# Kernel tuning notes

Measured on AMD Instinct MI355X. Metric: run time of the kernel, lower is better.

## Reference

```python
"""Hybrid parallel-head-group backbone block for a diffusion / flow-matching generator.

Inputs:
  x      (BATCH, SEQ, D_MODEL)      noisy latent tokens (flattened grid, row = t // GRID_W, col = t % GRID_W)
  c      (BATCH, D_MODEL)           per-sample conditioning vector (timestep + pooled condition)
  ctx    (BATCH, CTX_LEN, D_MODEL)  context tokens (un-noised prefix, no grid / no position)
  c_ctx  (D_MODEL,)                 learned constant conditioning vector for context tokens
  plus per-layer weights stacked over DEPTH on the leading axis.
Output:
  (BATCH, SEQ, D_MODEL) latent stream after DEPTH layers and a final RMSNorm.

Each layer: adaLN-modulated RMSNorm -> ONE combined input projection whose columns are
partitioned into three parallel head groups (multi-head latent attention with 2-D axial
decoupled rotary key | Conformer convolution module | chunked gMLP spatial gating unit),
group outputs concatenated -> ONE output projection -> gated residual; then
adaLN-modulated RMSNorm -> squared-ReLU MLP -> gated residual. Context tokens share all
weights, are modulated by c_ctx, and only read context; latent tokens read latent + context.
"""
import jax, jax.numpy as jnp
from jax import lax

D_MODEL = 1024
BATCH = 8
SEQ = 8192
DEPTH = 4

CTX_LEN = 256
GRID_W = 64
D_MIX = D_MODEL
MLA_HEADS = 8
MLA_NOPE = 64
MLA_ROPE = 32
MLA_V = 64
MLA_Q_RANK = 384
MLA_KV_RANK = 256
MLA_OUT = MLA_HEADS * MLA_V
ATTN_SCALE = (MLA_NOPE + MLA_ROPE) ** -0.5
Q_BLOCK = 128
ROPE_BASE = 10000.0
CONV_CH = 256
CONV_WIDTH = 31
SGU_HEADS = 4
SGU_HEAD_DIM = 64
SGU_CH = SGU_HEADS * SGU_HEAD_DIM
CHUNK = 128
D_FF = 4 * D_MODEL
EPS = 1e-6
IN_Q = MLA_Q_RANK
IN_KV = MLA_KV_RANK
IN_KR = MLA_ROPE
IN_CONV = 2 * CONV_CH
IN_SGU = 2 * SGU_CH
D_IN = IN_Q + IN_KV + IN_KR + IN_CONV + IN_SGU
IN_SPLITS = (IN_Q, IN_Q + IN_KV, IN_Q + IN_KV + IN_KR, IN_Q + IN_KV + IN_KR + IN_CONV)


def rmsnorm(x, g):
    xf = x.astype(jnp.float32)
    y = xf * lax.rsqrt(jnp.mean(xf * xf, -1, keepdims=True) + EPS)
    return (y * g.astype(jnp.float32)).astype(x.dtype)


def layernorm(x, g, b):
    xf = x.astype(jnp.float32)
    mu = jnp.mean(xf, -1, keepdims=True)
    var = jnp.mean(jnp.square(xf - mu), -1, keepdims=True)
    y = (xf - mu) * lax.rsqrt(var + EPS) * g.astype(jnp.float32) + b.astype(jnp.float32)
    return y.astype(x.dtype)


def modulate(h, shift, scale):
    return h * (1 + scale) + shift


def _rot(x, pos):
    n = x.shape[-1] // 2
    inv = 1.0 / (ROPE_BASE ** (jnp.arange(n, dtype=jnp.float32) / n))
    ang = pos.astype(jnp.float32)[:, None] * inv
    cos = jnp.cos(ang)[:, None, :]
    sin = jnp.sin(ang)[:, None, :]
    x1, x2 = x[..., :n], x[..., n:]
    return jnp.concatenate([x1 * cos - x2 * sin, x2 * cos + x1 * sin], -1).astype(x.dtype)


def rope_2d(x, row, col):
    h = x.shape[-1] // 2
    return jnp.concatenate([_rot(x[..., :h], row), _rot(x[..., h:], col)], -1)


def mla_q(z_q, qn_g, w_uq, row, col):
    b, l, _ = z_q.shape
    q = (rmsnorm(z_q, qn_g) @ w_uq).reshape(b, l, MLA_HEADS, MLA_NOPE + MLA_ROPE)
    q_nope, q_rope = q[..., :MLA_NOPE], q[..., MLA_NOPE:]
    if row is not None:
        q_rope = rope_2d(q_rope, row, col)
    return jnp.concatenate([q_nope, q_rope], -1)


def mla_kv(z_kv, z_kr, kvn_g, w_ukv, row, col):
    b, l, _ = z_kv.shape
    kv = (rmsnorm(z_kv, kvn_g) @ w_ukv).reshape(b, l, MLA_HEADS, MLA_NOPE + MLA_V)
    k_nope, v = kv[..., :MLA_NOPE], kv[..., MLA_NOPE:]
    k_rope = z_kr[:, :, None, :]
    if row is not None:
        k_rope = rope_2d(k_rope, row, col)
    k_rope = jnp.broadcast_to(k_rope, (b, l, MLA_HEADS, MLA_ROPE))
    return jnp.concatenate([k_nope, k_rope], -1), v


def attend(q, k, v):
    s = jnp.einsum('bqhd,bkhd->bhqk', q, k).astype(jnp.float32) * ATTN_SCALE
    p = jax.nn.softmax(s, axis=-1).astype(v.dtype)
    return jnp.einsum('bhqk,bkhd->bqhd', p, v)


def attend_blocked(q, k, v):
    b, l, h, dq = q.shape
    qb = q.reshape(b, l // Q_BLOCK, Q_BLOCK, h, dq).transpose(1, 0, 2, 3, 4)
    out = lax.map(lambda qi: attend(qi, k, v), qb)
    return out.transpose(1, 0, 2, 3, 4).reshape(b, l, h * v.shape[-1])


def conv_module(z, w, b, ln_g, ln_b):
    a, gate = jnp.split(z, 2, axis=-1)
    y = a * jax.nn.sigmoid(gate)
    y = lax.conv_general_dilated(
        y, w[:, None, :].astype(y.dtype), window_strides=(1,), padding='SAME',
        dimension_numbers=('NWC', 'WIO', 'NWC'), feature_group_count=CONV_CH) + b
    return jax.nn.silu(layernorm(y, ln_g, ln_b))


def sgu_module(z, ln_g, ln_b, w_s, b_s):
    z = jax.nn.gelu(z)
    u, v = jnp.split(z, 2, axis=-1)
    v = layernorm(v, ln_g, ln_b)
    bsz, l, _ = v.shape
    v = v.reshape(bsz, l // CHUNK, CHUNK, SGU_HEADS, SGU_HEAD_DIM)
    mixed = jnp.einsum('hpq,bnqhd->bnphd', w_s, v) + b_s.T[None, None, :, :, None]
    return u * mixed.reshape(bsz, l, SGU_CH)


def sq_relu_mlp(h, w1, w2):
    return jnp.square(jax.nn.relu(h @ w1)) @ w2


def setup_inputs(seed: int = 0) -> dict:
    key = jax.random.key(seed)
    ks = jax.random.split(key, 32)
    f32 = jnp.float32
    L = DEPTH

    def nrm(k, shape, scale):
        return jax.random.normal(k, shape, f32) * scale

    def gain(k, shape):
        return 1.0 + 0.05 * jax.random.normal(k, shape, f32)

    return {
        "x": nrm(ks[0], (BATCH, SEQ, D_MODEL), 1.0),
        "c": nrm(ks[1], (BATCH, D_MODEL), 1.0),
        "ctx": nrm(ks[2], (BATCH, CTX_LEN, D_MODEL), 1.0),
        "c_ctx": nrm(ks[3], (D_MODEL,), 1.0),
        "ada_w": nrm(ks[4], (L, D_MODEL, 6 * D_MODEL), 0.5 * D_MODEL ** -0.5),
        "ada_b": nrm(ks[5], (L, 6 * D_MODEL), 0.02),
        "norm1_g": gain(ks[6], (L, D_MODEL)),
        "norm2_g": gain(ks[7], (L, D_MODEL)),
        "w_in": nrm(ks[8], (L, D_MODEL, D_IN), D_MODEL ** -0.5),
        "q_norm_g": gain(ks[9], (L, MLA_Q_RANK)),
        "w_uq": nrm(ks[10], (L, MLA_Q_RANK, MLA_HEADS * (MLA_NOPE + MLA_ROPE)), MLA_Q_RANK ** -0.5),
        "kv_norm_g": gain(ks[11], (L, MLA_KV_RANK)),
        "w_ukv": nrm(ks[12], (L, MLA_KV_RANK, MLA_HEADS * (MLA_NOPE + MLA_V)), MLA_KV_RANK ** -0.5),
        "conv_w": nrm(ks[13], (L, CONV_WIDTH, CONV_CH), CONV_WIDTH ** -0.5),
        "conv_b": nrm(ks[14], (L, CONV_CH), 0.02),
        "conv_ln_g": gain(ks[15], (L, CONV_CH)),
        "conv_ln_b": nrm(ks[16], (L, CONV_CH), 0.02),
        "sgu_ln_g": gain(ks[17], (L, SGU_CH)),
        "sgu_ln_b": nrm(ks[18], (L, SGU_CH), 0.02),
        "sgu_w": nrm(ks[19], (L, SGU_HEADS, CHUNK, CHUNK), CHUNK ** -0.5),
        "sgu_b": gain(ks[20], (L, SGU_HEADS, CHUNK)),
        "w_out": nrm(ks[21], (L, D_MIX, D_MODEL), D_MIX ** -0.5),
        "w_ff1": nrm(ks[22], (L, D_MODEL, D_FF), D_MODEL ** -0.5),
        "w_ff2": nrm(ks[23], (L, D_FF, D_MODEL), D_FF ** -0.5),
        "final_g": gain(ks[24], (D_MODEL,)),
    }


def reference(x, c, ctx, c_ctx, ada_w, ada_b, norm1_g, norm2_g, w_in, q_norm_g, w_uq,
              kv_norm_g, w_ukv, conv_w, conv_b, conv_ln_g, conv_ln_b, sgu_ln_g, sgu_ln_b,
              sgu_w, sgu_b, w_out, w_ff1, w_ff2, final_g):
    bsz, seq, _ = x.shape
    n_ctx = ctx.shape[1]
    rows = seq // GRID_W
    row = jnp.repeat(jnp.arange(rows, dtype=jnp.int32), GRID_W)
    col = jnp.tile(jnp.arange(GRID_W, dtype=jnp.int32), rows)
    s_lat = jax.nn.silu(c)
    s_ctx = jax.nn.silu(c_ctx)
    cx = ctx
    for l in range(DEPTH):
        last = l == DEPTH - 1
        m_x = (s_lat @ ada_w[l] + ada_b[l])[:, None, :]
        m_c = s_ctx @ ada_w[l] + ada_b[l]
        sh1, sc1, g1, sh2, sc2, g2 = jnp.split(m_x, 6, axis=-1)
        csh1, csc1, cg1, csh2, csc2, cg2 = jnp.split(m_c, 6, axis=-1)

        zx = modulate(rmsnorm(x, norm1_g[l]), sh1, sc1) @ w_in[l]
        zc = modulate(rmsnorm(cx, norm1_g[l]), csh1, csc1) @ w_in[l]
        xq, xkv, xkr, xconv, xsgu = jnp.split(zx, IN_SPLITS, axis=-1)
        cq, ckv, ckr, cconv, csgu = jnp.split(zc, IN_SPLITS, axis=-1)

        q_x = mla_q(xq, q_norm_g[l], w_uq[l], row, col)
        k_x, v_x = mla_kv(xkv, xkr, kv_norm_g[l], w_ukv[l], row, col)
        k_c, v_c = mla_kv(ckv, ckr, kv_norm_g[l], w_ukv[l], None, None)
        a_x = attend_blocked(q_x, jnp.concatenate([k_c, k_x], 1), jnp.concatenate([v_c, v_x], 1))
        y_x = jnp.concatenate([
            a_x,
            conv_module(xconv, conv_w[l], conv_b[l], conv_ln_g[l], conv_ln_b[l]),
            sgu_module(xsgu, sgu_ln_g[l], sgu_ln_b[l], sgu_w[l], sgu_b[l]),
        ], axis=-1) @ w_out[l]
        x = x + g1 * y_x

        if not last:
            q_c = mla_q(cq, q_norm_g[l], w_uq[l], None, None)
            a_c = attend(q_c, k_c, v_c).reshape(bsz, n_ctx, MLA_OUT)
            y_c = jnp.concatenate([
                a_c,
                conv_module(cconv, conv_w[l], conv_b[l], conv_ln_g[l], conv_ln_b[l]),
                sgu_module(csgu, sgu_ln_g[l], sgu_ln_b[l], sgu_w[l], sgu_b[l]),
            ], axis=-1) @ w_out[l]
            cx = cx + cg1 * y_c

        x = x + g2 * sq_relu_mlp(modulate(rmsnorm(x, norm2_g[l]), sh2, sc2), w_ff1[l], w_ff2[l])
        if not last:
            cx = cx + cg2 * sq_relu_mlp(modulate(rmsnorm(cx, norm2_g[l]), csh2, csc2), w_ff1[l], w_ff2[l])

    return rmsnorm(x, final_g)
```

## Files before the change

kernel.hip:

```cpp
#include <hip/hip_runtime.h>
#include <hip/hip_bf16.h>
#include <hip/hip_cooperative_groups.h>
#include <cstdio>
#include <cstdint>
namespace cg = cooperative_groups;
#ifndef PHM
#define PHM 0xffff
#endif
#ifndef DUPM
#define DUPM 0
#endif
#define REPS(bit) for (int rep_ = 0, nrep_ = nrep_of((DUPM & (bit)) ? 2 : 1); rep_ < nrep_; ++rep_)
#ifndef ONE_LAUNCH
#define ONE_LAUNCH 1
#endif
typedef unsigned short bf16_t;
__device__ __forceinline__ float shx(float v, int o, int lane) { return __int_as_float(__builtin_amdgcn_ds_bpermute((lane ^ o) << 2, __float_as_int(v))); }
constexpr int T_LAT = 65536, ZP = 1792, LK = 8448;
namespace pg8 {
#define PG8_LAS __attribute__((address_space(3)))
typedef unsigned short bf16_t;
typedef short bf16x8 __attribute__((ext_vector_type(8)));
typedef float f32x4 __attribute__((ext_vector_type(4)));
typedef unsigned u32x4 __attribute__((ext_vector_type(4)));
// ... 43 lines not shown
    { auto r = __builtin_amdgcn_permlane32_swap(__float_as_uint(s), __float_as_uint(s), false, false); s = __uint_as_float(r[0]) + __uint_as_float(r[1]); }
    return s;
}
__device__ __forceinline__ float row_rstd16_q(const float* ssqx, int row, int fq) {
    const f32x4 s0 = *(const f32x4*)(ssqx + (size_t)row * 16 + 4 * fq); float s = (s0[0] + s0[1]) + (s0[2] + s0[3]);
    { auto r = __builtin_amdgcn_permlane16_swap(__float_as_uint(s), __float_as_uint(s), false, false); s = __uint_as_float(r[0]) + __uint_as_float(r[1]); }
    { auto r = __builtin_amdgcn_permlane32_swap(__float_as_uint(s), __float_as_uint(s), false, false); s = __uint_as_float(r[0]) + __uint_as_float(r[1]); }
    return rsqrtf(s * (1.0f / 1024.0f) + 1e-6f);
}
__device__ __forceinline__ float row_rstd16(const float* ssqx, int row) {
    const f32x4* sp = (const f32x4*)(ssqx + (size_t)row * 16); const f32x4 s0 = sp[0], s1 = sp[1], s2 = sp[2], s3 = sp[3];
    const float ss = (((s0[0] + s0[1]) + (s0[2] + s0[3])) + ((s1[0] + s1[1]) + (s1[2] + s1[3]))) + (((s2[0] + s2[1]) + (s2[2] + s2[3])) + ((s3[0] + s3[1]) + (s3[2] + s3[3])));
    return rsqrtf(ss * (1.0f / 1024.0f) + 1e-6f);
}
struct EpiZ {
    static constexpr bool PERM = true, AFTER_DRAIN = false, PREFETCH = false;
    bf16_t* Z; float* ssq; const float* ssqx; const float* shw;
    __device__ __forceinline__ void operator()(const f32x4 (&acc)[2][2][4][2], const Unit& u, int wr, int wc, int fr, int fq) const {
        const int row0 = u.pm * BM + wr * 64 + fr, col0 = u.pn * BM + wc * 32 + 8 * fq;
        const int mi = (u.pm * BM >= T_LAT) ? 8 : ((u.pm * BM) >> 13);
        float rs[2][4];
#pragma unroll
        for (int ai = 0; ai < 2; ++ai) {
#pragma unroll
            for (int m = 0; m < 4; ++m) { rs[ai][m] = row_rstd16_q(ssqx, row0 + ai * HALF + m * 16, fq); if (m & 1) asm volatile("" : "+v"(rs[ai][m - 1]), "+v"(rs[ai][m]) :: "memory"); } }
        f32x4 sw[2][2];
#pragma unroll
        for (int bj = 0; bj < 2; ++bj) { sw[bj][0] = *(const f32x4*)(shw + mi * 1792 + col0 + bj * HALF); sw[bj][1] = *(const f32x4*)(shw + mi * 1792 + col0 + bj * HALF + 4); }
#pragma unroll
        for (int ai = 0; ai < 2; ++ai)
#pragma unroll
            for (int m = 0; m < 4; ++m) { const int row = row0 + ai * HALF + m * 16; bf16_t* rowp = Z + (size_t)row * ZP + col0; const float r_ = rs[ai][m];
#pragma unroll
                for (int bj = 0; bj < 2; ++bj) { const f32x4 v0 = acc[ai][bj][m][0] * r_ + sw[bj][0], v1 = acc[ai][bj][m][1] * r_ + sw[bj][1];
                    *(u32x4*)(rowp + bj * HALF) = pack8(v0, v1);
                    const int hh = u.pn * 2 + bj;
                    if (hh < 5) { float s = (v0[0] * v0[0] + v0[1] * v0[1]) + (v0[2] * v0[2] + v0[3] * v0[3]) + (v1[0] * v1[0] + v1[1] * v1[1]) + (v1[2] * v1[2] + v1[3] * v1[3]);
                        s = sum_fq(s);
                        if (fq == 0) ssq[(size_t)row * 20 + hh * 4 + wc] = s; } }
                asm volatile("" ::: "memory"); }
    }
};
struct EpiQ {
    static constexpr bool PERM = true, AFTER_DRAIN = false, PREFETCH = false;
    bf16_t* Q; const float* ssq; const float* rope;
    __device__ __forceinline__ void operator()(const f32x4 (&acc)[2][2][4][2], const Unit& u, int wr, int wc, int fr, int fq) const {
        const int row0 = u.pm * BM + wr * 64 + fr, col0 = u.pn * BM + wc * 32 + 8 * fq;
        float rsq[2][4];
#pragma unroll
        for (int ai = 0; ai < 2; ++ai) {
#pragma unroll
            for (int m = 0; m < 4; ++m) { f32x4 s0 = {0.f, 0.f, 0.f, 0.f}; if (fq < 3) s0 = *(const f32x4*)(ssq + (size_t)(row0 + ai * HALF + m * 16) * 20 + 4 * fq);
                const float ss = sum_fq((s0[0] + s0[1]) + (s0[2] + s0[3]));
                rsq[ai][m] = rsqrtf(ss * (1.0f / 384.0f) + 1e-6f) * 0.14724444653041276f;
                if (m & 1) asm volatile("" : "+v"(rsq[ai][m - 1]), "+v"(rsq[ai][m]) :: "memory"); } }
#pragma unroll
        for (int ai = 0; ai < 2; ++ai)
#pragma unroll
            for (int m = 0; m < 4; ++m) { const int row = row0 + ai * HALF + m * 16;
// ... 3 lines not shown
                for (int bj = 0; bj < 2; ++bj) { const int c = col0 + bj * HALF; const int d = c % 96;
                    f32x4 v0 = acc[ai][bj][m][0] * rstd, v1 = acc[ai][bj][m][1] * rstd;
                    if (lat && d >= 64) { const int p0 = d - 64, g = p0 >> 4, j0 = (p0 & 15) >> 1; const int pos = g ? (t & 63) : (t >> 6);
                        const f32x4* tb = (const f32x4*)(rope + (pos * 8 + j0) * 2); const f32x4 c0 = tb[0], c1 = tb[1];
                        f32x4 r0, r1;
                        r0[0] = v0[0] * c0[0] - v0[1] * c0[1]; r0[1] = v0[1] * c0[0] + v0[0] * c0[1];
                        r0[2] = v0[2] * c0[2] - v0[3] * c0[3]; r0[3] = v0[3] * c0[2] + v0[2] * c0[3];
                        r1[0] = v1[0] * c1[0] - v1[1] * c1[1]; r1[1] = v1[1] * c1[0] + v1[0] * c1[1];
                        r1[2] = v1[2] * c1[2] - v1[3] * c1[3]; r1[3] = v1[3] * c1[2] + v1[2] * c1[3];
                        v0 = r0; v1 = r1; }
                    *(u32x4*)(Q + (size_t)row * 768 + c) = pack8(v0, v1); }
                asm volatile("" ::: "memory"); }
    }
};
struct EpiKV {
    static constexpr bool PERM = true, AFTER_DRAIN = false, PREFETCH = false;
    bf16_t* KN; bf16_t* V; const float* ssq;
    __device__ __forceinline__ void operator()(const f32x4 (&acc)[2][2][4][2], const Unit& u, int wr, int wc, int fr, int fq) const {
        const int row0 = u.pm * BM + wr * 64 + fr; const int d = (wc & 1) * 32 + 8 * fq; bf16_t* dst = (wc < 2) ? KN : V;
        float rsq[2][4];
#pragma unroll
        for (int ai = 0; ai < 2; ++ai)
#pragma unroll
            for (int m = 0; m < 4; ++m) { f32x4 s0 = {0.f, 0.f, 0.f, 0.f}; if (fq < 2) s0 = *(const f32x4*)(ssq + (size_t)(row0 + ai * HALF + m * 16) * 20 + 12 + 4 * fq);
                const float ss = sum_fq((s0[0] + s0[1]) + (s0[2] + s0[3]));
                rsq[ai][m] = rsqrtf(ss * (1.0f / 256.0f) + 1e-6f); if (m == 3) asm volatile("" : "+v"(rsq[ai][0]), "+v"(rsq[ai][1]), "+v"(rsq[ai][2]), "+v"(rsq[ai][3]) :: "memory"); }
#pragma unroll
        for (int ai = 0; ai < 2; ++ai)
#pragma unroll
            for (int m = 0; m < 4; ++m) { const int row = row0 + ai * HALF + m * 16;
                const float rstd = rsq[ai][m];
                int b, kpos; if (row < T_LAT) { b = row >> 13; kpos = 256 + (row & 8191); } else { const int rc = row - T_LAT; b = rc >> 8; kpos = rc & 255; }
#pragma unroll
                for (int bj = 0; bj < 2; ++bj) { const int head = u.pn * 2 + bj;
                    const f32x4 v0 = acc[ai][bj][m][0] * rstd, v1 = acc[ai][bj][m][1] * rstd;
                    *(u32x4*)(dst + ((size_t)(b * 8 + head) * LK + kpos) * 64 + d) = pack8(v0, v1); }
                asm volatile("" ::: "memory"); }
    }
};
struct EpiRes {
    static constexpr bool PERM = true, AFTER_DRAIN = false, PREFETCH = false;
    bf16_t* XB; const float* gate;
    bf16_t* XS; float* ssqx; const float* stab;
    __device__ __forceinline__ void operator()(const f32x4 (&acc)[2][2][4][2], const Unit& u, int wr, int wc, int fr, int fq) const {
        const int trow = u.pm * BM; const int mi = (trow >= T_LAT) ? 8 : (trow >> 13);
        const int row0 = trow + wr * 64 + fr, col0 = u.pn * BM + wc * 32 + 8 * fq;
        f32x4 gv[2][2];
#pragma unroll
        for (int bj = 0; bj < 2; ++bj) { gv[bj][0] = *(const f32x4*)(gate + mi * 6144 + col0 + bj * HALF); gv[bj][1] = *(const f32x4*)(gate + mi * 6144 + col0 + bj * HALF + 4); }
        f32x4 tv[2][2] = {};
        if (stab) {
#pragma unroll
            for (int bj = 0; bj < 2; ++bj) { tv[bj][0] = *(const f32x4*)(stab + mi * 1024 + col0 + bj * HALF); tv[bj][1] = *(const f32x4*)(stab + mi * 1024 + col0 + bj * HALF + 4); } }
#pragma unroll
        for (int ai = 0; ai < 2; ++ai) {
            u32x4 xv[4][2];
// ... 5 lines not shown
            for (int m = 0; m < 4; ++m) { const size_t off = (size_t)(row0 + ai * HALF + m * 16) * 1024 + col0;
                float sq = 0.f;
#pragma unroll
                for (int bj = 0; bj < 2; ++bj) { const u32x4 xr = xv[m][bj];
                    const f32x4 x0 = {__uint_as_float(xr[0] << 16), __uint_as_float(xr[0] & 0xffff0000u), __uint_as_float(xr[1] << 16), __uint_as_float(xr[1] & 0xffff0000u)};
                    const f32x4 x1 = {__uint_as_float(xr[2] << 16), __uint_as_float(xr[2] & 0xffff0000u), __uint_as_float(xr[3] << 16), __uint_as_float(xr[3] & 0xffff0000u)};
                    const f32x4 y0 = x0 + gv[bj][0] * acc[ai][bj][m][0], y1 = x1 + gv[bj][1] * acc[ai][bj][m][1];
                    *(u32x4*)(XB + off + bj * HALF) = pack8(y0, y1);
                    if (stab) { *(u32x4*)(XS + off + bj * HALF) = pack8(y0 * tv[bj][0], y1 * tv[bj][1]);
                        sq += ((y0[0] * y0[0] + y0[1] * y0[1]) + (y0[2] * y0[2] + y0[3] * y0[3])) + ((y1[0] * y1[0] + y1[1] * y1[1]) + (y1[2] * y1[2] + y1[3] * y1[3])); } }
                if (stab) { sq = sum_fq(sq); if (fq == 0) ssqx[(size_t)(row0 + ai * HALF + m * 16) * 16 + u.pn * 4 + wc] = sq; } }
            asm volatile("" ::: "memory"); }
    }
};
struct EpiPart {
    static constexpr bool PERM = true, AFTER_DRAIN = false, PREFETCH = false;
    float* P;
    __device__ __forceinline__ void operator()(const f32x4 (&acc)[2][2][4][2], const Unit& u, int wr, int wc, int fr, int fq) const {
        const int row0 = u.pm * BM + wr * 64 + fr, col0 = u.pn * BM + wc * 32 + 8 * fq;
#pragma unroll
        for (int ai = 0; ai < 2; ++ai)
#pragma unroll
            for (int m = 0; m < 4; ++m) { float* rowp = P + (size_t)(row0 + ai * HALF + m * 16) * 1024 + col0;
#pragma unroll
                for (int bj = 0; bj < 2; ++bj) { *(f32x4*)(rowp + bj * HALF) = acc[ai][bj][m][0]; *(f32x4*)(rowp + bj * HALF + 4) = acc[ai][bj][m][1]; }
                asm volatile("" ::: "memory"); }
    }
};
struct EpiFF1 {
    static constexpr bool PERM = true, AFTER_DRAIN = false, PREFETCH = true;
    bf16_t* H; const float* ssqx; const float* shw; int row_base;
    mutable float rsv[2][4]; mutable f32x4 sw[2][2];
    __device__ __forceinline__ void prefetch(const Unit& u, int wr, int wc, int fr, int fq) const {
        const int row0 = row_base + u.pm * BM + wr * 64 + fr, col0 = u.pn * BM + wc * 32 + 8 * fq;
        const int mi = (row_base + u.pm * BM >= T_LAT) ? 8 : ((row_base + u.pm * BM) >> 13);
#pragma unroll
        for (int bj = 0; bj < 2; ++bj) { sw[bj][0] = *(const f32x4*)(shw + mi * 4096 + col0 + bj * HALF); sw[bj][1] = *(const f32x4*)(shw + mi * 4096 + col0 + bj * HALF + 4); }
#pragma unroll
        for (int ai = 0; ai < 2; ++ai)
#pragma unroll
            for (int m = 0; m < 4; ++m) rsv[ai][m] = row_rstd16_q(ssqx, row0 + ai * HALF + m * 16, fq);
    }
    __device__ __forceinline__ void operator()(const f32x4 (&acc)[2][2][4][2], const Unit& u, int wr, int wc, int fr, int fq) const {
        const int row0 = row_base + u.pm * BM + wr * 64 + fr, col0 = u.pn * BM + wc * 32 + 8 * fq;
#pragma unroll
        for (int ai = 0; ai < 2; ++ai)
#pragma unroll
            for (int m = 0; m < 4; ++m) { const int row = row0 + ai * HALF + m * 16; bf16_t* rowp = H + (size_t)row * 4096 + col0; const float rs = rsv[ai][m];
#pragma unroll
                for (int bj = 0; bj < 2; ++bj) { f32x4 v0 = acc[ai][bj][m][0] * rs + sw[bj][0], v1 = acc[ai][bj][m][1] * rs + sw[bj][1];
#pragma unroll
                    for (int e = 0; e < 4; ++e) { const float a = fmaxf(v0[e], 0.f), b = fmaxf(v1[e], 0.f); v0[e] = a * a; v1[e] = b * b; }
                    *(u32x4*)(rowp + bj * HALF) = pack8(v0, v1); }
                asm volatile("" ::: "memory"); }
    }
};
template <class Epi, class Sched, bool ALIGN_EPI, bool SP2, int KC, int LDAC, int LDBC = KC>
__device__ __forceinline__ void gemm_phase(PG8_LAS unsigned char* lds, const Gemm g, const Sched& S, const Epi& E, int tid_in) {
    int tid_l = tid_in; asm volatile("" : "+v"(tid_l));
// ... 36 lines not shown
    S.a_ready(cur);
    if constexpr (SP2) {
        PG8_STAGE(PG8_SB(0, 0), cB, voffB); PG8_STAGE(PG8_SB(0, 1), cB + hstepB, voffB); PG8_STAGE(PG8_SA(0, 0), cA, voffA); PG8_STAGE(PG8_SA(0, 1), cA + hstepA, voffA);
        if (wr == 1) PG8_BAR;
        PG8_WAIT_V(2); PG8_BAR;
        PG8_STAGE(PG8_SB(1, 0), cB + kstep, voffB); PG8_STAGE(PG8_SA(1, 0), cA + kstep, voffA); PG8_STAGE(PG8_SB(1, 1), cB + hstepB + kstep, voffB);
        PG8_WAIT_V(6); PG8_BAR;
    } else {
        PG8_STAGE(PG8_SB(0, 0), cB, voffB); PG8_STAGE(PG8_SA(0, 0), cA, voffA); PG8_STAGE(PG8_SB(0, 1), cB + hstepB, voffB); PG8_STAGE(PG8_SA(0, 1), cA + hstepA, voffA);
        if (wr == 1) PG8_BAR;
        PG8_WAIT_V(4); PG8_BAR;
        PG8_STAGE(PG8_SB(1, 0), cB + kstep, voffB); PG8_STAGE(PG8_SA(1, 0), cA + kstep, voffA); PG8_STAGE(PG8_SB(1, 1), cB + hstepB + kstep, voffB);
        PG8_WAIT_V(6); PG8_BAR;
    }
    for (;;) {
        if constexpr (Epi::PREFETCH) { int lp_; asm volatile("v_mbcnt_lo_u32_b32 %0, -1, 0\n\tv_mbcnt_hi_u32_b32 %0, -1, %0" : "=&v"(lp_)); E.prefetch(cur, wr, wc, lp_ & 15, lp_ >> 4); }
        const bool has_next = S.next(ui + 1, nxt);
        const char* nA = has_next ? (const char*)g.A + (size_t)nxt.pm * tstepA : cA; const char* nB = has_next ? (const char*)g.Bt + (size_t)nxt.pn * tstepB : cB;
        for (int t = 0; t < nt; t += 2) {
            const bool last = (t == nt - 2);
            const char* a1 = cA + (size_t)(t + 1) * kstep;
            const char* a2 = last ? nA : cA + (size_t)(t + 2) * kstep; const char* b2 = last ? nB : cB + (size_t)(t + 2) * kstep;
            const char* a3 = a2 + kstep; const char* b3 = b2 + kstep;
            if (last && has_next) S.a_ready(nxt);
            if constexpr (SP2) {
            PG8_LDB(B0, 0, 0); PG8_LDB(B1, 0, 1); PG8_SCHED; PG8_LDA(At, 0, 0); PG8_STAGE(PG8_SA(1, 1), a1 + hstepA, voffA);
            PG8_WAIT_V(8); PG8_WAIT_L(0); PG8_BAR; PG8_MMA(0, 0, At, B0); PG8_MMA(0, 1, At, B1); PG8_BAR; PG8_SCHED;
            PG8_LDA(At, 0, 1); PG8_STAGE(PG8_SB(0, 0), b2, voffB); PG8_STAGE(PG8_SB(0, 1), b2 + hstepB, voffB); PG8_STAGE(PG8_SA(0, 0), a2, voffA);
            PG8_WAIT_V(8); PG8_WAIT_L(0); PG8_BAR; PG8_MMA(1, 0, At, B0); PG8_MMA(1, 1, At, B1); PG8_BAR; PG8_SCHED;
            PG8_LDB(B0, 1, 0); PG8_LDB(B1, 1, 1); PG8_SCHED; PG8_LDA(At, 1, 0); PG8_STAGE(PG8_SA(0, 1), a2 + hstepA, voffA);
            PG8_WAIT_V(8); PG8_WAIT_L(0); PG8_BAR; PG8_MMA(0, 0, At, B0); PG8_MMA(0, 1, At, B1); PG8_BAR; PG8_SCHED;
// ... 213 lines not shown
__device__ __forceinline__ void attn_unit(const bf16_t* __restrict__ Qb, const bf16_t* __restrict__ KNh, const bf16_t* __restrict__ KRb, const bf16_t* __restrict__ Vh,
                                          bf16_t* __restrict__ Ob, int nkeys, char* lds, int tid_in) {
  int tid_l = tid_in; asm volatile("" : "+v"(tid_l));
  const int tid = tid_l, wid = tid >> 6, lane = tid & 63, r32 = lane & 31, hi = lane >> 5;
  char* V_lds = lds; char* K_lds = lds + 3 * SHM_V;
  float* ws = (float*)(lds + 3 * SHM_V + 2 * SHM_K) + wid * 64; float* li_l = ws; float* al_l = ws + 32;
  float m_reg = 0.f, l_reg = 0.f; f32x16 o[2] = {}; f32x16 negm = {}; bf16x8 qr[6];
  const bf16_t* Qw = Qb + (long)(wid * QBLK + r32) * 768 + hi * 8;
#pragma unroll
  for (int d0 = 0; d0 < 6; ++d0) qr[d0] = *reinterpret_cast<const bf16x8*>(Qw + d0 * 16);
  const int sr = tid >> 3, sc = (tid & 7) * 8, vst0 = v_st_nat(sr, sc), kst0 = KSWZ(sr, sc * 2);
  const bool krt = tid < 256; const int rr_ = (tid >> 2) & 63, rc_ = (tid & 3) * 8, kst1 = KSWZ(rr_, 128 + rc_ * 2);
  const int vb0 = (int)(uintptr_t)V_lds + v_rd_base(lane);
  const int kaddr = (int)(uintptr_t)K_lds + r32 * 208 + hi * 16;
  struct { bf16x8 vs, ks, kr; } sr_[2];
#define SLOAD(i, k0) do { sr_[i].vs = *reinterpret_cast<const bf16x8*>(&Vh[(long)((k0) + sr) * 64 + sc]); sr_[i].ks = *reinterpret_cast<const bf16x8*>(&KNh[(long)((k0) + sr) * 64 + sc]); \
    if (krt) sr_[i].kr = *reinterpret_cast<const bf16x8*>(&KRb[(long)((k0) + rr_) * 32 + rc_]); } while (0)
#define SWRITE(b, voff, i) do { *(bf16x8*)(V_lds + (voff) + vst0) = sr_[i].vs; *(bf16x8*)(K_lds + (b) * SHM_K + kst0) = sr_[i].ks; \
    if (krt) *(bf16x8*)(K_lds + (b) * SHM_K + kst1) = sr_[i].kr; } while (0)
#define SWAIT() do { asm volatile("s_waitcnt vmcnt(3)" ::: "memory"); } while (0)
#define RESC(a) do { if (__any((a) < 1.f)) { if (hi == 0) al_l[r32] = (a); asm volatile("s_waitcnt lgkmcnt(0)" ::: "memory"); l_reg *= (a); \
    _Pragma("unroll") for (int d = 0; d < 2; ++d) _Pragma("unroll") for (int r = 0; r < 16; ++r) o[d][r] *= al_l[crow(r, hi)]; } } while (0)
  f32x16 pA0, pA1, pB0, pB1; float alA, alB; bf16x8 pa0, pa1, pa2, pa3; VFr vf; const int NT = nkeys / KVBLK;
  constexpr int SE = 0, SO = 1;
  int vprev = 0, vcur = SHM_V, vnext = 2 * SHM_V;
#define ROT() do { const int t_ = vprev; vprev = vcur; vcur = vnext; vnext = t_; } while (0)
  SLOAD(SE, 0); asm volatile("s_waitcnt vmcnt(0)" ::: "memory"); SWRITE(0, 0, SE); __syncthreads();
  phaseA<0, false>(pA0, pA1, pB0, pB1, pa0, pa1, pa2, pa3, qr, negm, kaddr, vf, vb0, l_reg);
  alA = decide<true>(rowmax32(pA0, pA1), pA0, pA1, m_reg, negm);
  SLOAD(SO, KVBLK); if (2 < NT) SLOAD(SE, 2 * KVBLK);
  SWAIT(); SWRITE(1, SHM_V, SO); __syncthreads();
  for (int j = 1; j + 1 < NT; j += 2) {
// ... 16 lines not shown
  (void)phaseB<false>(o, pa0, pa1, pa2, pa3, vf, vb0 + vcur, pB0, pB1);
#undef ROT
  { auto rr = __builtin_amdgcn_permlane32_swap(__float_as_uint(l_reg), __float_as_uint(l_reg), false, false); l_reg = __uint_as_float(rr[0]) + __uint_as_float(rr[1]); }
  if (hi == 0) li_l[r32] = l_reg;
  asm volatile("s_waitcnt lgkmcnt(0)" ::: "memory");
  float rli[16];
#pragma unroll
  for (int r = 0; r < 16; ++r) rli[r] = __builtin_amdgcn_rcpf(li_l[crow(r, hi)]);
  bf16_t* Ow = Ob + (long)(wid * QBLK) * 1024;
#pragma unroll
  for (int r = 0; r < 16; ++r) { int orow = crow(r, hi);
#pragma unroll
    for (int d0 = 0; d0 < 2; ++d0) { const float v = o[d0][r] * rli[r]; Ow[(long)orow * 1024 + d0 * 32 + r32] = (bf16_t)(cvtpk(v, v) & 0xffffu); } }
  __syncthreads();
#undef SLOAD
#undef SWRITE
#undef SWAIT
#undef RESC
}
}
#define LAS __attribute__((address_space(3)))
typedef unsigned short bf16_t;
typedef float f32x4 __attribute__((ext_vector_type(4)));
typedef unsigned u32x4 __attribute__((ext_vector_type(4)));
typedef unsigned u32x2 __attribute__((ext_vector_type(2)));
typedef short bf16x8 __attribute__((ext_vector_type(8)));
using att::f32x16;
#define LDS_WAIT() asm volatile("s_waitcnt lgkmcnt(0)" ::: "memory")

constexpr int NWAVES = 8, NTHREADS = 512;
// ... 1 lines not shown
constexpr int TL = BATCH * SEQ, TC = BATCH * CTXL, MALL = TL + TC;
constexpr size_t MiB = 1u << 20;
constexpr size_t WS_ROPE = 64 * 1024, WS_MODS = 1 * MiB, WS_SSQ = 2 * MiB, WS_WIN = 8 * MiB, WS_WUQ = 22 * MiB, WS_WUKV = 25 * MiB, WS_WOUT = 27 * MiB,
                 WS_W1 = 35 * MiB, WS_W2 = 67 * MiB, WS_CX = 99 * MiB, WS_XN = 107 * MiB, WS_Z = 239 * MiB, WS_Q = 470 * MiB, WS_KN = 569 * MiB, WS_KR = 635 * MiB,
                 WS_V = 640 * MiB, WS_Y = 706 * MiB, WS_H = 239 * MiB, WS_END = 838 * MiB,
                 WS_SSQX = 838 * MiB, WS_SHW = 843 * MiB, WS_STAB = 844 * MiB, WS_XB = 845 * MiB, WS_PART = 977 * MiB, WS_END2 = 1009 * MiB;
static_assert(WS_SSQ + (size_t)MALL * 20 * 4 <= WS_WIN && WS_XN + (size_t)MALL * D * 2 <= WS_Z && WS_Z + (size_t)MALL * ZP * 2 <= WS_Q && WS_Q + (size_t)MALL * 768 * 2 <= WS_KN &&
              WS_KN + (size_t)64 * LK * 64 * 2 <= WS_KR && WS_KR + (size_t)8 * LK * 32 * 2 <= WS_V && WS_V + (size_t)64 * LK * 64 * 2 <= WS_Y && WS_Y + (size_t)MALL * D * 2 <= WS_END &&
              WS_H + (size_t)MALL * DFF * 2 <= WS_END && WS_MODS + (size_t)DEPTH * 9 * 6144 * 4 <= WS_SSQ, "ws map");
constexpr int SHW_IN = 1792, SHW_L = 9 * (1792 + 4096);
static_assert(WS_SSQX + (size_t)MALL * 16 * 4 <= WS_SHW && WS_SHW + (size_t)DEPTH * SHW_L * 4 <= WS_STAB && WS_STAB + (size_t)DEPTH * 2 * 9 * 1024 * 4 <= WS_XB && WS_XB + (size_t)MALL * D * 2 <= WS_PART && WS_PART + (size_t)4 * TC * D * 4 <= WS_END2, "ws map 2");
constexpr int LDS_BYTES = 147456;

struct Args { const float* in[25]; float* out; unsigned char* ws; int ph_lo, ph_hi; };

__device__ __forceinline__ float row16_sum(float v) {
    v += __int_as_float(__builtin_amdgcn_update_dpp(0, __float_as_int(v), 0xB1, 0xF, 0xF, false));
    v += __int_as_float(__builtin_amdgcn_update_dpp(0, __float_as_int(v), 0x4E, 0xF, 0xF, false));
    v += __int_as_float(__builtin_amdgcn_update_dpp(0, __float_as_int(v), 0x141, 0xF, 0xF, false));
    v += __int_as_float(__builtin_amdgcn_update_dpp(0, __float_as_int(v), 0x140, 0xF, 0xF, false));
    return v;
}
__device__ __forceinline__ float half_sum(float v) {
    v = row16_sum(v);
    { auto r = __builtin_amdgcn_permlane16_swap(__float_as_uint(v), __float_as_uint(v), false, false); v = __uint_as_float(r[0]) + __uint_as_float(r[1]); }
    return v;
}
__device__ __forceinline__ float wave_sum(float v, int lane) {
    v = half_sum(v);
    { auto r = __builtin_amdgcn_permlane32_swap(__float_as_uint(v), __float_as_uint(v), false, false); v = __uint_as_float(r[0]) + __uint_as_float(r[1]); }
    return v;
}
__device__ __forceinline__ float sigmoid_f(float x) { return __builtin_amdgcn_rcpf(1.f + __expf(-x)); }
__device__ __forceinline__ float gelu_tanh(float x) { const float u = 0.7978845608028654f * (x + 0.044715f * x * x * x); return x * __builtin_amdgcn_rcpf(1.f + __expf(-2.f * u)); }
__device__ __forceinline__ float bf2f(unsigned short h) { return __uint_as_float((unsigned)h << 16); }
__device__ __forceinline__ unsigned pk2(float lo, float hi) { return pg8::cvt_pk_bf16(lo, hi); }
__device__ __forceinline__ int rope_new(int i) { const int g = i >> 4, w = i & 15; return 16 * g + 2 * (w & 7) + (w >> 3); }
__device__ __forceinline__ int rowmap(int mode, int n) {
    if (mode == 1) return (n >= 640 && n < 672) ? 640 + rope_new(n - 640) : n;
    if (mode == 2) { const int h = n / 96, d = n - h * 96; return d >= 64 ? h * 96 + 64 + rope_new(d - 64) : n; }
    return n;
}
__device__ __forceinline__ void transpose_item(const float* W, int K, int N, bf16_t* WT, const float* kscale, int mode, LAS float* scr, int item, int lane) {
    const int nblk = N / 32, kb = item / nblk, nb = item % nblk, k0 = 64 * kb, n0 = 32 * nb;
#pragma unroll 8
// ... 292 lines not shown
__device__ __forceinline__ void phase_sgu(const Ctx& F, int l, int nrows, int rot) {
    const bf16_t* Z = (const bf16_t*)(F.ws + WS_Z); bf16_t* Y = (bf16_t*)(F.ws + WS_Y);
    const float* lg = F.in[17] + l * 256; const float* lb = F.in[18] + l * 256; const float* sw = F.in[19] + (size_t)l * 4 * 128 * 128; const float* sb = F.in[20] + l * 4 * 128;
    const int lane = F.lane, r32 = lane & 31, hi = lane >> 5;
    const int c8 = (lane & 31) * 8;
    f32x4 g0 = *(const f32x4*)(lg + c8), g1 = *(const f32x4*)(lg + c8 + 4), b0 = *(const f32x4*)(lb + c8), b1 = *(const f32x4*)(lb + c8 + 4);
    const int nunits = nrows / 128;
    for (int un = (F.bx - rot + F.G) % F.G; un < nunits; un += F.G) {
        const int r0 = un * 128;
        __syncthreads();
#pragma unroll
        for (int i = 0; i < 8; ++i) { const int q = F.wave * 16 + 2 * i + hi; const u32x4 raw = *(const u32x4*)(Z + (size_t)(r0 + q) * ZP + 1440 + c8);
            float a[8]; float s = 0.f;
#pragma unroll
            for (int e = 0; e < 4; ++e) { a[2 * e] = gelu_tanh(__uint_as_float(raw[e] << 16)); a[2 * e + 1] = gelu_tanh(__uint_as_float(raw[e] & 0xffff0000u)); s += a[2 * e] + a[2 * e + 1]; }
            s = half_sum(s);
            const float mu = s * (1.0f / 256.0f); float q2 = 0.f;
#pragma unroll
            for (int e = 0; e < 8; ++e) { a[e] -= mu; q2 += a[e] * a[e]; }
            q2 = half_sum(q2);
            const float rstd = rsqrtf(q2 * (1.0f / 256.0f) + 1e-6f);
            u32x4 o4; o4.x = pk2(a[0] * rstd * g0[0] + b0[0], a[1] * rstd * g0[1] + b0[1]); o4.y = pk2(a[2] * rstd * g0[2] + b0[2], a[3] * rstd * g0[3] + b0[3]);
            o4.z = pk2(a[4] * rstd * g1[0] + b1[0], a[5] * rstd * g1[1] + b1[1]); o4.w = pk2(a[6] * rstd * g1[2] + b1[2], a[7] * rstd * g1[3] + b1[3]);
            *(u32x4*)(F.ldsg + (c8 >> 6) * 16384 + (q >> 6) * 8192 + att::v_st(q & 63, c8 & 63)) = o4; }
        __syncthreads();
        const int h = F.wave >> 1, ph = F.wave & 1;
        f32x16 o[2][2] = {};
#pragma unroll
        for (int kt = 0; kt < 2; ++kt) { const int vb = (int)(uintptr_t)F.ldsg + h * 16384 + kt * 8192 + att::v_rd_base(lane);
#pragma unroll
            for (int mt = 0; mt < 2; ++mt) { bf16x8 pa[4]; const float* wr_ = sw + ((size_t)h * 128 + ph * 64 + mt * 32 + r32) * 128 + kt * 64 + hi * 8;
#pragma unroll
                for (int ks = 0; ks < 4; ++ks) { const f32x4 w0 = *(const f32x4*)(wr_ + ks * 16), w1 = *(const f32x4*)(wr_ + ks * 16 + 4); const u32x4 pw = pg8::pack8(w0, w1); pa[ks] = *reinterpret_cast<const bf16x8*>(&pw); }
                att::pv_one<0>(o[mt][0], vb, pa[0], pa[1], pa[2], pa[3]); att::pv_one<1>(o[mt][1], vb, pa[0], pa[1], pa[2], pa[3]); } }
        {
// ... 66 lines not shown
                  pg8::EpiKV E{(bf16_t*)(F.ws + WS_KN), (bf16_t*)(F.ws + WS_V), ssq}; pg8::gemm_phase<pg8::EpiKV, pg8::StaticOrder, true, true, 256, 1792>(F.lds, g, S, E, F.tid); }
                if (PHM & 64) REPS(64) { SETLANE(); phase_conv(F, l, Mx, 56); }
                if (PHM & 128) REPS(128) { SETLANE(); phase_sgu(F, l, Mx, 88); }
                if (PHM & 256) REPS(256) { SETLANE(); phase_krope(F); }
            }
            else if (sub == 2) { if (PHM & 512) REPS(512) { SETLANE(); phase_attn(F, !last); } }
            else if (sub == 3) { if (PHM & 1024) REPS(1024) { SETLANE(); pg8::Gemm g{Y, (const bf16_t*)(F.ws + WS_WOUT) + (size_t)l * D * D, Mx, D, D, D}; pg8::StaticOrder S; S.init(Mx, D, F.G, F.bx);
                pg8::EpiRes E{(bf16_t*)(F.ws + WS_XB), mods_l + 2048, XN, ssqx, stab + ((size_t)l * 2 + 1) * 9 * 1024};
                pg8::gemm_phase<pg8::EpiRes, pg8::StaticOrder, true, true, 1024, 1024>(F.lds, g, S, E, F.tid); } }
            else if (sub == 4) { if (PHM & 4096) REPS(4096) { SETLANE();
                unsigned* cnt = (unsigned*)F.ws + 3600 + 64 * l;
                const bf16_t* W1 = (const bf16_t*)(F.ws + WS_W1) + (size_t)l * DFF * D;
                if (!last) {
                    pg8::Gemm g{XN + (size_t)TL * D, W1, TC, DFF, D, D}; pg8::CountingOrder S; S.S.init(TC, DFF, F.G, F.bx); S.cnt = cnt;
                    pg8::EpiFF1 E{H, ssqx, shw + (size_t)l * SHW_L + 9 * SHW_IN, TL}; pg8::gemm_phase<pg8::EpiFF1, pg8::CountingOrder, true, true, 1024, 1024>(F.lds, g, S, E, F.tid); }
                SETLANE();
                {
                    pg8::Gemm g{XN, W1, TL, DFF, D, D}; pg8::StaticOrder S; S.init(TL, DFF, F.G, F.bx);
                    pg8::EpiFF1 E{H, ssqx, shw + (size_t)l * SHW_L + 9 * SHW_IN, 0}; pg8::gemm_phase<pg8::EpiFF1, pg8::StaticOrder, true, true, 1024, 1024>(F.lds, g, S, E, F.tid); }
                SETLANE();
                if (!last) {
                    const int q = F.bx - 128; const bool mine = q >= 0 && q < 128; const int ks = q >> 5, t = q & 31;
                    if (mine) {
                        if (F.tid == 0) { unsigned sp = 0; while (__hip_atomic_load(cnt, __ATOMIC_RELAXED, __HIP_MEMORY_SCOPE_AGENT) < 1024u) { __builtin_amdgcn_s_sleep(2); if (++sp > (1u << 22)) break; } }
                        __syncthreads(); __builtin_amdgcn_fence(__ATOMIC_ACQUIRE, "agent"); asm volatile("s_waitcnt vmcnt(0)" ::: "memory"); }
                    pg8::Gemm g{H + (size_t)TL * DFF + (mine ? ks : 0) * 1024, (const bf16_t*)(F.ws + WS_W2) + (size_t)l * D * DFF + (mine ? ks : 0) * 1024, TC, D, 1024, DFF};
                    pg8::OneUnit S{t >> 2, t & 3, mine};
                    pg8::EpiPart E{(float*)(F.ws + WS_PART) + (size_t)(mine ? ks : 0) * TC * D}; pg8::gemm_phase<pg8::EpiPart, pg8::OneUnit, true, true, 1024, 4096, 4096>(F.lds, g, S, E, F.tid); }
                } }
            else { if (PHM & 8192) REPS(8192) { SETLANE();
                if (!last) phase_ctx_finish(F, mods_l + 5120 + 8 * 6144, stab + ((size_t)(l + 1) * 2 + 0) * 9 * 1024 + 8 * 1024);
                SETLANE();
                pg8::Gemm g{H, (const bf16_t*)(F.ws + WS_W2) + (size_t)l * D * DFF, TL, D, DFF, DFF}; pg8::StaticOrder S; S.init(TL, D, F.G, F.bx);
                pg8::EpiRes E{(bf16_t*)(F.ws + WS_XB), mods_l + 5120, XN, ssqx, last ? (const float*)nullptr : stab + ((size_t)(l + 1) * 2 + 0) * 9 * 1024};
                pg8::gemm_phase<pg8::EpiRes, pg8::StaticOrder, true, true, 4096, 4096>(F.lds, g, S, E, F.tid); } }
        }
        if (ph + 1 < ph_hi_u) { if (ph == ph_lo_u) cg::this_grid().sync(); else xcd_barrier(gbar); }
    }
}

constexpr int NPHASES = 3 + 6 * DEPTH;
extern "C" void kernel_launch(void* const* d_in, const int* in_sizes, int n_in, void* d_out, int out_size, void* d_ws, size_t ws_size, hipStream_t stream) {
    static int grid = 0;
    if (grid == 0) {
        if (n_in != 25 || out_size != TL * D || ws_size < WS_END2) { fprintf(stderr, "kernel_launch: unexpected shapes: n_in %d out %d ws %zu (need %zu)\n", n_in, out_size, ws_size, (size_t)WS_END2); grid = -1; return; }
        int dev = 0, cus = 0, per_cu = 0;
        hipGetDevice(&dev); hipDeviceGetAttribute(&cus, hipDeviceAttributeMultiprocessorCount, dev);
// ... 20 lines not shown
```

Baseline: 14.50 ms.

## Drop FF1 epilogue prefetch, use buffer loads in attention, revert DPP reductions

Removes the PREFETCH hook that loaded FF1 epilogue row scales and shift weights before the main loop, so those loads now happen inside the epilogue. Attention K/V/rope staging switches from plain global loads to raw buffer loads with a buffer resource descriptor. The DPP/permlane wave and half-wave sums are replaced by ds_bpermute butterfly loops, and several SETLANE calls between GEMM phases are removed. Together this mixes undoing earlier micro-optimisations with one new load path. The epilogue loads become exposed latency again, and the bpermute reductions go through the LDS crossbar.

```diff
diff --git a/kernel.hip b/kernel.hip
--- a/kernel.hip
+++ b/kernel.hip
@@ -81,7 +81,7 @@
     return rsqrtf(ss * (1.0f / 1024.0f) + 1e-6f);
 }
 struct EpiZ {
-    static constexpr bool PERM = true, AFTER_DRAIN = false, PREFETCH = false;
+    static constexpr bool PERM = true, AFTER_DRAIN = false;
     bf16_t* Z; float* ssq; const float* ssqx; const float* shw;
     __device__ __forceinline__ void operator()(const f32x4 (&acc)[2][2][4][2], const Unit& u, int wr, int wc, int fr, int fq) const {
         const int row0 = u.pm * BM + wr * 64 + fr, col0 = u.pn * BM + wc * 32 + 8 * fq;
@@ -109,7 +109,7 @@
     }
 };
 struct EpiQ {
-    static constexpr bool PERM = true, AFTER_DRAIN = false, PREFETCH = false;
+    static constexpr bool PERM = true, AFTER_DRAIN = false;
     bf16_t* Q; const float* ssq; const float* rope;
     __device__ __forceinline__ void operator()(const f32x4 (&acc)[2][2][4][2], const Unit& u, int wr, int wc, int fr, int fq) const {
         const int row0 = u.pm * BM + wr * 64 + fr, col0 = u.pn * BM + wc * 32 + 8 * fq;
@@ -143,7 +143,7 @@
     }
 };
 struct EpiKV {
-    static constexpr bool PERM = true, AFTER_DRAIN = false, PREFETCH = false;
+    static constexpr bool PERM = true, AFTER_DRAIN = false;
     bf16_t* KN; bf16_t* V; const float* ssq;
     __device__ __forceinline__ void operator()(const f32x4 (&acc)[2][2][4][2], const Unit& u, int wr, int wc, int fr, int fq) const {
         const int row0 = u.pm * BM + wr * 64 + fr; const int d = (wc & 1) * 32 + 8 * fq; bf16_t* dst = (wc < 2) ? KN : V;
@@ -168,7 +168,7 @@
     }
 };
 struct EpiRes {
-    static constexpr bool PERM = true, AFTER_DRAIN = false, PREFETCH = false;
+    static constexpr bool PERM = true, AFTER_DRAIN = false;
     bf16_t* XB; const float* gate;
     bf16_t* XS; float* ssqx; const float* stab;
     __device__ __forceinline__ void operator()(const f32x4 (&acc)[2][2][4][2], const Unit& u, int wr, int wc, int fr, int fq) const {
@@ -204,7 +204,7 @@
     }
 };
 struct EpiPart {
-    static constexpr bool PERM = true, AFTER_DRAIN = false, PREFETCH = false;
+    static constexpr bool PERM = true, AFTER_DRAIN = false;
     float* P;
     __device__ __forceinline__ void operator()(const f32x4 (&acc)[2][2][4][2], const Unit& u, int wr, int wc, int fr, int fq) const {
         const int row0 = u.pm * BM + wr * 64 + fr, col0 = u.pn * BM + wc * 32 + 8 * fq;
@@ -218,21 +218,19 @@
     }
 };
 struct EpiFF1 {
-    static constexpr bool PERM = true, AFTER_DRAIN = false, PREFETCH = true;
+    static constexpr bool PERM = true, AFTER_DRAIN = false;
     bf16_t* H; const float* ssqx; const float* shw; int row_base;
-    mutable float rsv[2][4]; mutable f32x4 sw[2][2];
-    __device__ __forceinline__ void prefetch(const Unit& u, int wr, int wc, int fr, int fq) const {
+    __device__ __forceinline__ void operator()(const f32x4 (&acc)[2][2][4][2], const Unit& u, int wr, int wc, int fr, int fq) const {
         const int row0 = row_base + u.pm * BM + wr * 64 + fr, col0 = u.pn * BM + wc * 32 + 8 * fq;
         const int mi = (row_base + u.pm * BM >= T_LAT) ? 8 : ((row_base + u.pm * BM) >> 13);
+        f32x4 sw[2][2];
 #pragma unroll
         for (int bj = 0; bj < 2; ++bj) { sw[bj][0] = *(const f32x4*)(shw + mi * 4096 + col0 + bj * HALF); sw[bj][1] = *(const f32x4*)(shw + mi * 4096 + col0 + bj * HALF + 4); }
-#pragma unroll
-        for (int ai = 0; ai < 2; ++ai)
-#pragma unroll
-            for (int m = 0; m < 4; ++m) rsv[ai][m] = row_rstd16_q(ssqx, row0 + ai * HALF + m * 16, fq);
-    }
-    __device__ __forceinline__ void operator()(const f32x4 (&acc)[2][2][4][2], const Unit& u, int wr, int wc, int fr, int fq) const {
-        const int row0 = row_base + u.pm * BM + wr * 64 + fr, col0 = u.pn * BM + wc * 32 + 8 * fq;
+        float rsv[2][4];
+#pragma unroll
+        for (int ai = 0; ai < 2; ++ai) {
+#pragma unroll
+            for (int m = 0; m < 4; ++m) { rsv[ai][m] = row_rstd16_q(ssqx, row0 + ai * HALF + m * 16, fq); if (m & 1) asm volatile("" : "+v"(rsv[ai][m - 1]), "+v"(rsv[ai][m]) :: "memory"); } }
 #pragma unroll
         for (int ai = 0; ai < 2; ++ai)
 #pragma unroll
@@ -299,7 +297,6 @@
         PG8_WAIT_V(6); PG8_BAR;
     }
     for (;;) {
-        if constexpr (Epi::PREFETCH) { int lp_; asm volatile("v_mbcnt_lo_u32_b32 %0, -1, 0\n\tv_mbcnt_hi_u32_b32 %0, -1, %0" : "=&v"(lp_)); E.prefetch(cur, wr, wc, lp_ & 15, lp_ >> 4); }
         const bool has_next = S.next(ui + 1, nxt);
         const char* nA = has_next ? (const char*)g.A + (size_t)nxt.pm * tstepA : cA; const char* nB = has_next ? (const char*)g.Bt + (size_t)nxt.pn * tstepB : cB;
         for (int t = 0; t < nt; t += 2) {
@@ -543,8 +540,13 @@
   const int vb0 = (int)(uintptr_t)V_lds + v_rd_base(lane);
   const int kaddr = (int)(uintptr_t)K_lds + r32 * 208 + hi * 16;
   struct { bf16x8 vs, ks, kr; } sr_[2];
-#define SLOAD(i, k0) do { sr_[i].vs = *reinterpret_cast<const bf16x8*>(&Vh[(long)((k0) + sr) * 64 + sc]); sr_[i].ks = *reinterpret_cast<const bf16x8*>(&KNh[(long)((k0) + sr) * 64 + sc]); \
-    if (krt) sr_[i].kr = *reinterpret_cast<const bf16x8*>(&KRb[(long)((k0) + rr_) * 32 + rc_]); } while (0)
+  typedef unsigned v4u_t __attribute__((ext_vector_type(4)));
+  const __amdgpu_buffer_rsrc_t rV = __builtin_amdgcn_make_buffer_rsrc((void*)Vh, 0, LK * 64 * 2, 0x00020000);
+  const __amdgpu_buffer_rsrc_t rK = __builtin_amdgcn_make_buffer_rsrc((void*)KNh, 0, LK * 64 * 2, 0x00020000);
+  const __amdgpu_buffer_rsrc_t rR = __builtin_amdgcn_make_buffer_rsrc((void*)KRb, 0, LK * 32 * 2, 0x00020000);
+  const int goff_kv = (sr * 64 + sc) * 2, goff_kr = (rr_ * 32 + rc_) * 2;
+#define BLD(R, VO, SO) __builtin_bit_cast(bf16x8, __builtin_amdgcn_raw_buffer_load_b128(R, VO, SO, 0))
+#define SLOAD(i, k0) do { sr_[i].vs = BLD(rV, goff_kv, (k0) * 128); sr_[i].ks = BLD(rK, goff_kv, (k0) * 128); if (krt) sr_[i].kr = BLD(rR, goff_kr, (k0) * 64); } while (0)
 #define SWRITE(b, voff, i) do { *(bf16x8*)(V_lds + (voff) + vst0) = sr_[i].vs; *(bf16x8*)(K_lds + (b) * SHM_K + kst0) = sr_[i].ks; \
     if (krt) *(bf16x8*)(K_lds + (b) * SHM_K + kst1) = sr_[i].kr; } while (0)
 #define SWAIT() do { asm volatile("s_waitcnt vmcnt(3)" ::: "memory"); } while (0)
@@ -591,6 +593,7 @@
     for (int d0 = 0; d0 < 2; ++d0) { const float v = o[d0][r] * rli[r]; Ow[(long)orow * 1024 + d0 * 32 + r32] = (bf16_t)(cvtpk(v, v) & 0xffffu); } }
   __syncthreads();
 #undef SLOAD
+#undef BLD
 #undef SWRITE
 #undef SWAIT
 #undef RESC
@@ -622,21 +625,9 @@
 
 struct Args { const float* in[25]; float* out; unsigned char* ws; int ph_lo, ph_hi; };
 
-__device__ __forceinline__ float row16_sum(float v) {
-    v += __int_as_float(__builtin_amdgcn_update_dpp(0, __float_as_int(v), 0xB1, 0xF, 0xF, false));
-    v += __int_as_float(__builtin_amdgcn_update_dpp(0, __float_as_int(v), 0x4E, 0xF, 0xF, false));
-    v += __int_as_float(__builtin_amdgcn_update_dpp(0, __float_as_int(v), 0x141, 0xF, 0xF, false));
-    v += __int_as_float(__builtin_amdgcn_update_dpp(0, __float_as_int(v), 0x140, 0xF, 0xF, false));
-    return v;
-}
-__device__ __forceinline__ float half_sum(float v) {
-    v = row16_sum(v);
-    { auto r = __builtin_amdgcn_permlane16_swap(__float_as_uint(v), __float_as_uint(v), false, false); v = __uint_as_float(r[0]) + __uint_as_float(r[1]); }
-    return v;
-}
 __device__ __forceinline__ float wave_sum(float v, int lane) {
-    v = half_sum(v);
-    { auto r = __builtin_amdgcn_permlane32_swap(__float_as_uint(v), __float_as_uint(v), false, false); v = __uint_as_float(r[0]) + __uint_as_float(r[1]); }
+#pragma unroll
+    for (int o = 1; o < 64; o <<= 1) v += shx(v, o, lane);
     return v;
 }
 __device__ __forceinline__ float sigmoid_f(float x) { return __builtin_amdgcn_rcpf(1.f + __expf(-x)); }
@@ -959,11 +950,13 @@
             float a[8]; float s = 0.f;
 #pragma unroll
             for (int e = 0; e < 4; ++e) { a[2 * e] = gelu_tanh(__uint_as_float(raw[e] << 16)); a[2 * e + 1] = gelu_tanh(__uint_as_float(raw[e] & 0xffff0000u)); s += a[2 * e] + a[2 * e + 1]; }
-            s = half_sum(s);
+#pragma unroll
+            for (int o = 1; o < 32; o <<= 1) s += shx(s, o, lane);
             const float mu = s * (1.0f / 256.0f); float q2 = 0.f;
 #pragma unroll
             for (int e = 0; e < 8; ++e) { a[e] -= mu; q2 += a[e] * a[e]; }
-            q2 = half_sum(q2);
+#pragma unroll
+            for (int o = 1; o < 32; o <<= 1) q2 += shx(q2, o, lane);
             const float rstd = rsqrtf(q2 * (1.0f / 256.0f) + 1e-6f);
             u32x4 o4; o4.x = pk2(a[0] * rstd * g0[0] + b0[0], a[1] * rstd * g0[1] + b0[1]); o4.y = pk2(a[2] * rstd * g0[2] + b0[2], a[3] * rstd * g0[3] + b0[3]);
             o4.z = pk2(a[4] * rstd * g1[0] + b1[0], a[5] * rstd * g1[1] + b1[1]); o4.w = pk2(a[6] * rstd * g1[2] + b1[2], a[7] * rstd * g1[3] + b1[3]);
@@ -1060,11 +1053,9 @@
                 if (!last) {
                     pg8::Gemm g{XN + (size_t)TL * D, W1, TC, DFF, D, D}; pg8::CountingOrder S; S.S.init(TC, DFF, F.G, F.bx); S.cnt = cnt;
                     pg8::EpiFF1 E{H, ssqx, shw + (size_t)l * SHW_L + 9 * SHW_IN, TL}; pg8::gemm_phase<pg8::EpiFF1, pg8::CountingOrder, true, true, 1024, 1024>(F.lds, g, S, E, F.tid); }
-                SETLANE();
                 {
                     pg8::Gemm g{XN, W1, TL, DFF, D, D}; pg8::StaticOrder S; S.init(TL, DFF, F.G, F.bx);
                     pg8::EpiFF1 E{H, ssqx, shw + (size_t)l * SHW_L + 9 * SHW_IN, 0}; pg8::gemm_phase<pg8::EpiFF1, pg8::StaticOrder, true, true, 1024, 1024>(F.lds, g, S, E, F.tid); }
-                SETLANE();
                 if (!last) {
                     const int q = F.bx - 128; const bool mine = q >= 0 && q < 128; const int ks = q >> 5, t = q & 31;
                     if (mine) {
@@ -1076,7 +1067,6 @@
                 } }
             else { if (PHM & 8192) REPS(8192) { SETLANE();
                 if (!last) phase_ctx_finish(F, mods_l + 5120 + 8 * 6144, stab + ((size_t)(l + 1) * 2 + 0) * 9 * 1024 + 8 * 1024);
-                SETLANE();
                 pg8::Gemm g{H, (const bf16_t*)(F.ws + WS_W2) + (size_t)l * D * DFF, TL, D, DFF, DFF}; pg8::StaticOrder S; S.init(TL, D, F.G, F.bx);
                 pg8::EpiRes E{(bf16_t*)(F.ws + WS_XB), mods_l + 5120, XN, ssqx, last ? (const float*)nullptr : stab + ((size_t)(l + 1) * 2 + 0) * 9 * 1024};
                 pg8::gemm_phase<pg8::EpiRes, pg8::StaticOrder, true, true, 4096, 4096>(F.lds, g, S, E, F.tid); } }
```

Result: no change. 14.41 ms (-0.6%).
